# Kernel tuning notes

Hardware: AMD Instinct MI355X
Metric: run time of the kernel (lower is better)

The kernel has to match this reference:

```python
"""One layer of a hybrid decoder trunk with parallel gated token mixers.

Layer i:
  h  = RMSNorm(x)
  [q|k|v|z|xBC|dt|g_a|g_b] = h @ W_in            (one combined input projection)
  y_a = MoBA block-sparse attention (QK-norm, NoPE, top-3 past blocks + own block) -> W_o_attn
  y_b = Mamba-2 SSD mixer (causal depthwise conv on xBC, chunked scan, SiLU gate, grouped RMSNorm) -> W_o_ssm
  x  = x + (sigmoid(g_a) * y_a + sigmoid(g_b) * y_b) @ W_out
  x  = x + SwiGLU(RMSNorm(x))
  x  = x + (p[i] @ W_ple_proj) * sigmoid(RMSNorm(x) @ W_ple_gate)

Inputs: x (BATCH, SEQ, D_MODEL), p (DEPTH, BATCH, SEQ, 256), per-layer weights stacked on a leading DEPTH axis.
Output: (BATCH, SEQ, D_MODEL).
"""
import math
import jax, jax.numpy as jnp
from jax import lax
import numpy as np

D_MODEL = 1024
BATCH = 2
SEQ = 8192
DEPTH = 1

EPS = 1e-6
PLE_DIM = 256
ATTN_HEADS = 16
HEAD_DIM = 64
ATTN_WIDTH = ATTN_HEADS * HEAD_DIM
MOBA_BLOCK = 256
MOBA_TOPK = 3
Q_CHUNK = 32
SSM_INNER = 2 * D_MODEL
SSM_HEADDIM = 64
SSM_HEADS = SSM_INNER // SSM_HEADDIM
SSM_GROUPS = 4
SSM_STATE = 128
SSM_CONV = 4
SSM_CHUNK = 128
CONV_DIM = SSM_INNER + 2 * SSM_GROUPS * SSM_STATE
DT_MIN = 0.001
DT_MAX = 0.1
D_FF = -(-8 * D_MODEL // (3 * 256)) * 256
IN_SPLITS = (ATTN_WIDTH, ATTN_WIDTH, ATTN_WIDTH, SSM_INNER, CONV_DIM, SSM_HEADS, D_MODEL, D_MODEL)
IN_DIM = sum(IN_SPLITS)
IN_OFFSETS = tuple(np.cumsum(IN_SPLITS)[:-1].tolist())


def rms_norm(x, g):
    xf = x.astype(jnp.float32)
    y = xf * lax.rsqrt(jnp.mean(xf * xf, axis=-1, keepdims=True) + EPS)
    return (y * g.astype(jnp.float32)).astype(x.dtype)


def split_heads(t, b_, s):
    return t.reshape(b_, s, ATTN_HEADS, HEAD_DIM).transpose(0, 2, 1, 3)


def moba_attention(q, k, v):
    """q, k, v: (b, H, s, Dh) with q, k already RMS-normalised per head. Returns (b, H, s, Dh)."""
    b_, nh, s, dh = q.shape
    nb = -(-s // MOBA_BLOCK)
    pad = nb * MOBA_BLOCK - s
    kp = jnp.pad(k, ((0, 0), (0, 0), (0, pad), (0, 0)))
    vp = jnp.pad(v, ((0, 0), (0, 0), (0, pad), (0, 0)))
    kb = kp.reshape(b_, nh, nb, MOBA_BLOCK, dh)
    vb = vp.reshape(b_, nh, nb, MOBA_BLOCK, dh)
    k_mean = jnp.mean(kb.astype(jnp.float32), axis=3)
    topk = min(MOBA_TOPK, nb)
    scale = dh ** -0.5
    bidx = jnp.arange(b_)[:, None, None, None]
    hidx = jnp.arange(nh)[None, :, None, None]
    blk_ids = jnp.arange(nb)

    def chunk(ci):
        start = ci * Q_CHUNK
        qc = lax.dynamic_slice_in_dim(q, start, Q_CHUNK, axis=2)
        qpos = start + jnp.arange(Q_CHUNK)
        own = start // MOBA_BLOCK
        gate = jnp.einsum('bhqd,bhnd->bhqn', qc.astype(jnp.float32), k_mean)
        gate = jnp.where(blk_ids < own, gate, -jnp.inf)
        _, sel = lax.top_k(gate, topk)
        sel_ok = sel < own
        ks = kb[bidx, hidx, sel]
        vs = vb[bidx, hidx, sel]
        s_sel = jnp.einsum('bhqd,bhqtkd->bhqtk', qc, ks, preferred_element_type=jnp.float32) * scale
        s_sel = jnp.where(sel_ok[..., None], s_sel, -jnp.inf)
        ko = lax.dynamic_slice_in_dim(kp, own * MOBA_BLOCK, MOBA_BLOCK, axis=2)
        vo = lax.dynamic_slice_in_dim(vp, own * MOBA_BLOCK, MOBA_BLOCK, axis=2)
        s_own = jnp.einsum('bhqd,bhkd->bhqk', qc, ko, preferred_element_type=jnp.float32) * scale
        kpos = own * MOBA_BLOCK + jnp.arange(MOBA_BLOCK)
        s_own = jnp.where(kpos[None, :] <= qpos[:, None], s_own, -jnp.inf)
        scores = jnp.concatenate([s_sel.reshape(b_, nh, Q_CHUNK, topk * MOBA_BLOCK), s_own], axis=-1)
        probs = jax.nn.softmax(scores, axis=-1).astype(v.dtype)
        p_sel = probs[..., :topk * MOBA_BLOCK].reshape(b_, nh, Q_CHUNK, topk, MOBA_BLOCK)
        p_own = probs[..., topk * MOBA_BLOCK:]
        return (jnp.einsum('bhqtk,bhqtkd->bhqd', p_sel, vs)
                + jnp.einsum('bhqk,bhkd->bhqd', p_own, vo))

    out = lax.map(chunk, jnp.arange(s // Q_CHUNK))
    return out.transpose(1, 2, 0, 3, 4).reshape(b_, nh, s, dh)


def causal_depthwise_conv(u, w, b):
    ch = u.shape[-1]
    out = lax.conv_general_dilated(u, w[:, None, :].astype(u.dtype), (1,), [(SSM_CONV - 1, 0)],
                                   dimension_numbers=('NWC', 'WIO', 'NWC'), feature_group_count=ch)
    return out + b.astype(u.dtype)


def segsum(a):
    t = a.shape[-1]
    xr = jnp.broadcast_to(a[..., :, None], a.shape + (t,))
    xr = jnp.where(jnp.tril(jnp.ones((t, t), bool), -1), xr, 0.0)
    cs = jnp.cumsum(xr, axis=-2)
    return jnp.where(jnp.tril(jnp.ones((t, t), bool)), cs, -jnp.inf)


def ssd_chunked(xh, dt, a_head, bm, cm):
    """Mamba-2 SSD. xh (b,s,h,p), dt (b,s,h), a_head (h,), bm/cm (b,s,g,n); all float32."""
    b_, s, h, p = xh.shape
    g, n = bm.shape[-2], bm.shape[-1]
    j = h // g
    L = SSM_CHUNK
    c = s // L
    xdt = (xh * dt[..., None]).reshape(b_, c, L, g, j, p)
    a = (dt * a_head).reshape(b_, c, L, h).transpose(0, 3, 1, 2)
    a_cs = jnp.cumsum(a, axis=-1)
    bc = bm.reshape(b_, c, L, g, n)
    cc = cm.reshape(b_, c, L, g, n)
    decay_in = jnp.exp(segsum(a)).reshape(b_, g, j, c, L, L)
    cb = jnp.einsum('bclgn,bcsgn->bgcls', cc, bc)
    y_diag = jnp.einsum('bgjcls,bcsgjp->bclgjp', cb[:, :, None] * decay_in, xdt)
    w_end = jnp.exp(a_cs[..., -1:] - a_cs).transpose(0, 2, 3, 1).reshape(b_, c, L, g, j)
    chunk_states = jnp.einsum('bclgn,bclgjp->bcgjpn', bc, xdt * w_end[..., None])
    chunk_decay = jnp.exp(a_cs[..., -1]).reshape(b_, g, j, c).transpose(3, 0, 1, 2)

    def step(state, inp):
        dec, new = inp
        return state * dec[..., None, None] + new, state

    init = jnp.zeros((b_, g, j, p, n), jnp.float32)
    _, prev = lax.scan(step, init, (chunk_decay, chunk_states.transpose(1, 0, 2, 3, 4, 5)))
    prev = prev.transpose(1, 0, 2, 3, 4, 5)
    w_start = jnp.exp(a_cs).transpose(0, 2, 3, 1).reshape(b_, c, L, g, j)
    y_off = jnp.einsum('bclgn,bcgjpn->bclgjp', cc, prev) * w_start[..., None]
    return (y_diag + y_off).reshape(b_, s, h, p)


def mamba2_mixer(z, xbc, dt_raw, conv_w, conv_b, dt_bias, a_log, d_skip, norm_g):
    b_, s, _ = z.shape
    f32 = jnp.float32
    xbc = jax.nn.silu(causal_depthwise_conv(xbc, conv_w, conv_b))
    xs, bm, cm = jnp.split(xbc, [SSM_INNER, SSM_INNER + SSM_GROUPS * SSM_STATE], axis=-1)
    dt = jax.nn.softplus(dt_raw.astype(f32) + dt_bias.astype(f32))
    a_head = -jnp.exp(a_log.astype(f32))
    xh = xs.astype(f32).reshape(b_, s, SSM_HEADS, SSM_HEADDIM)
    y = ssd_chunked(xh, dt, a_head,
                    bm.astype(f32).reshape(b_, s, SSM_GROUPS, SSM_STATE),
                    cm.astype(f32).reshape(b_, s, SSM_GROUPS, SSM_STATE))
    y = y + d_skip.astype(f32)[:, None] * xh
    y = y.reshape(b_, s, SSM_INNER) * jax.nn.silu(z.astype(f32))
    y = y.reshape(b_, s, SSM_GROUPS, SSM_INNER // SSM_GROUPS)
    y = y * lax.rsqrt(jnp.mean(y * y, axis=-1, keepdims=True) + EPS)
    return (y.reshape(b_, s, SSM_INNER) * norm_g.astype(f32)).astype(z.dtype)


def setup_inputs(seed: int = 0) -> dict:
    key = jax.random.key(seed)
    ks = jax.random.split(key, 24)
    f32 = jnp.float32

    def normal(k, shape, scale):
        return jax.random.normal(k, shape, f32) * scale

    def gain(k, shape):
        return 1.0 + 0.02 * jax.random.normal(k, shape, f32)

    dt0 = jnp.exp(jax.random.uniform(ks[9], (DEPTH, SSM_HEADS), f32, math.log(DT_MIN), math.log(DT_MAX)))
    return {
        "x": normal(ks[0], (BATCH, SEQ, D_MODEL), 1.0),
        "p": normal(ks[1], (DEPTH, BATCH, SEQ, PLE_DIM), 1.0),
        "ln1_g": gain(ks[2], (DEPTH, D_MODEL)),
        "w_in": normal(ks[3], (DEPTH, D_MODEL, IN_DIM), D_MODEL ** -0.5),
        "q_norm_g": gain(ks[4], (DEPTH, HEAD_DIM)),
        "k_norm_g": gain(ks[5], (DEPTH, HEAD_DIM)),
        "w_o_attn": normal(ks[6], (DEPTH, ATTN_WIDTH, D_MODEL), ATTN_WIDTH ** -0.5),
        "conv_w": normal(ks[7], (DEPTH, SSM_CONV, CONV_DIM), SSM_CONV ** -0.5),
        "conv_b": normal(ks[8], (DEPTH, CONV_DIM), 0.02),
        "dt_bias": dt0 + jnp.log(-jnp.expm1(-dt0)),
        "a_log": jnp.log(jax.random.uniform(ks[10], (DEPTH, SSM_HEADS), f32, 1.0, 16.0)),
        "d_skip": gain(ks[11], (DEPTH, SSM_HEADS)),
        "ssm_norm_g": gain(ks[12], (DEPTH, SSM_INNER)),
        "w_o_ssm": normal(ks[13], (DEPTH, SSM_INNER, D_MODEL), SSM_INNER ** -0.5),
        "w_out": normal(ks[14], (DEPTH, D_MODEL, D_MODEL), D_MODEL ** -0.5),
        "ln2_g": gain(ks[15], (DEPTH, D_MODEL)),
        "w_gate_up": normal(ks[16], (DEPTH, D_MODEL, 2 * D_FF), D_MODEL ** -0.5),
        "w_down": normal(ks[17], (DEPTH, D_FF, D_MODEL), D_FF ** -0.5),
        "ln3_g": gain(ks[18], (DEPTH, D_MODEL)),
        "w_ple_gate": normal(ks[19], (DEPTH, D_MODEL, D_MODEL), D_MODEL ** -0.5),
        "w_ple_proj": normal(ks[20], (DEPTH, PLE_DIM, D_MODEL), PLE_DIM ** -0.5),
    }


def reference(x, p, ln1_g, w_in, q_norm_g, k_norm_g, w_o_attn, conv_w, conv_b, dt_bias, a_log,
              d_skip, ssm_norm_g, w_o_ssm, w_out, ln2_g, w_gate_up, w_down, ln3_g, w_ple_gate,
              w_ple_proj):
    b_, s, _ = x.shape
    for i in range(DEPTH):
        h = rms_norm(x, ln1_g[i])
        proj = h @ w_in[i]
        q, k, v, z, xbc, dt_raw, gate_a, gate_b = jnp.split(proj, IN_OFFSETS, axis=-1)
        qh = rms_norm(split_heads(q, b_, s), q_norm_g[i])
        kh = rms_norm(split_heads(k, b_, s), k_norm_g[i])
        vh = split_heads(v, b_, s)
        att = moba_attention(qh, kh, vh)
        y_a = att.transpose(0, 2, 1, 3).reshape(b_, s, ATTN_WIDTH) @ w_o_attn[i]
        y_b = mamba2_mixer(z, xbc, dt_raw, conv_w[i], conv_b[i], dt_bias[i], a_log[i],
                           d_skip[i], ssm_norm_g[i]) @ w_o_ssm[i]
        merged = jax.nn.sigmoid(gate_a) * y_a + jax.nn.sigmoid(gate_b) * y_b
        x = x + merged @ w_out[i]
        h2 = rms_norm(x, ln2_g[i])
        g_ff, u_ff = jnp.split(h2 @ w_gate_up[i], 2, axis=-1)
        x = x + (jax.nn.silu(g_ff) * u_ff) @ w_down[i]
        h3 = rms_norm(x, ln3_g[i])
        x = x + (p[i] @ w_ple_proj[i]) * jax.nn.sigmoid(h3 @ w_ple_gate[i])
    return x
```

## Files before the change

### kernel.hip

```cpp
#include <hip/hip_runtime.h>
#include <hip/hip_cooperative_groups.h>
#include <cstdio>
#include <cstdint>
namespace cg = cooperative_groups;
namespace pg8 {
#define PG8_LAS __attribute__((address_space(3)))
typedef unsigned short bf16_t;
typedef short bf16x8 __attribute__((ext_vector_type(8)));
typedef float f32x4 __attribute__((ext_vector_type(4)));
typedef unsigned u32x4 __attribute__((ext_vector_type(4)));
constexpr int BM = 256, BK = 64, HALF = 128, HTB = HALF * BK * 2  , STAGE_BYTES = 8 * HTB, NXCD = 8, WGM = 4;

__host__ __device__ __forceinline__ int lds_byte(int r, int c) { const int st = (r >> 4) * 2 + (c >> 5), rr = r & 15, cc = c & 31, ob = rr * 64 + cc * 2; return st * 1024 + (ob ^ (((ob >> 9) & 1) << 5)); }
__host__ __device__ __forceinline__ void stage_rc(int b, int& R, int& C) { const int st = b / 1024, sb = b % 1024, swz = sb ^ (((sb >> 9) & 1) << 5); R = (st >> 1) * 16 + swz / 64; C = (st & 1) * 32 + (swz % 64) / 2; }
__host__ __device__ __forceinline__ int perm32(int rho) { const int n = rho >> 4, i = rho & 15; return 8 * (i >> 2) + 4 * n + (i & 3); }

struct Unit { int pm, pn; };
struct Gemm { const bf16_t* A; const bf16_t* Bt; int M, N, K; };

struct StaticOrder {
    int nM, nN, nwg, G, c;
    __host__ __device__ void init(int M, int N, int G_, int c_) { nM = M / BM; nN = N / BM; nwg = nM * nN; G = G_; c = c_; }
    __host__ __device__ bool next(int i, Unit& u) const {
        const long L = (long)i * G + c; if (L >= nwg) return false;
        int wgid = (int)L; { const int q = nwg / NXCD, r = nwg % NXCD, xcd = wgid % NXCD, off = wgid / NXCD; wgid = (xcd < r ? xcd * (q + 1) : r * (q + 1) + (xcd - r) * q) + off; }
        const int nig = WGM * nN, gid = wgid / nig, fm = gid * WGM, gsz = (nM - fm) < WGM ? (nM - fm) : WGM;
        u.pm = fm + ((wgid % nig) % gsz); u.pn = (wgid % nig) / gsz; return true;
    }
    __device__ __forceinline__ void a_ready(const Unit&) const {}
    __device__ __forceinline__ void done(const Unit&) const {}
};

__device__ __forceinline__ unsigned cvt_pk_bf16(float lo, float hi) { unsigned r; asm volatile("v_cvt_pk_bf16_f32 %0, %1, %2" : "=v"(r) : "v"(lo), "v"(hi)); return r; }
typedef float f32x2 __attribute__((ext_vector_type(2)));
__device__ __forceinline__ int fresh_lane() { int l; asm volatile("v_mbcnt_lo_u32_b32 %0, -1, 0\n\tv_mbcnt_hi_u32_b32 %0, -1, %0" : "=v"(l)); return l; }
template <class Epi, class Sched, bool ALIGN_EPI = false, bool SP2 = false>
__device__ __forceinline__ void gemm_phase(PG8_LAS unsigned char* lds, const Gemm g, const Sched& S, const Epi& E, int wave_s) {
    const int lane = fresh_lane(), tid = wave_s * 64 + lane, wid = wave_s, wr = wid >> 2, wc = wid & 3, fr = lane & 15, fq = lane >> 4;
    const int K = g.K, nt = K / BK;
    unsigned voffA[2], voffB[2];
#pragma unroll
    for (int i = 0; i < 2; ++i) { int R, C; stage_rc(tid * 16 + i * 8192, R, C); const int Rb = Epi::PERM ? ((R & ~31) + perm32(R & 31)) : R;
        voffA[i] = (unsigned)(R * K + C) * 2u; voffB[i] = (unsigned)(Rb * K + C) * 2u; }
    const size_t kstep = (size_t)(BK * 2);
    const size_t hstep = (size_t)HALF * K * 2;
    const size_t tstep = 2 * hstep;
    const unsigned ldsw = (unsigned)wid * 1024u;
    const int aoff = lds_byte(wr * 64 + fr, fq * 8), boff = lds_byte(wc * 32 + fr, fq * 8);
#define PG8_SA(b, h) (((b) * 2 + (h)) * HTB)
#define PG8_SB(b, h) ((4 + (b) * 2 + (h)) * HTB)
#define PG8_STAGE(bufoff, gbase, voff) do { _Pragma("unroll") for (int _i = 0; _i < 2; ++_i) \
        __builtin_amdgcn_global_load_lds((const unsigned*)((const char*)(gbase) + (voff)[_i]), (PG8_LAS unsigned*)(lds + (bufoff) + ldsw + _i * 8192), 16, 0, 0); } while (0)
#define PG8_LDA(dst, b, h) do { _Pragma("unroll") for (int m = 0; m < 4; ++m) _Pragma("unroll") for (int k = 0; k < 2; ++k) dst[m][k] = *(const PG8_LAS bf16x8*)(lds + PG8_SA(b, h) + aoff + m * 2048 + k * 1024); } while (0)
#define PG8_LDB(dst, b, h) do { _Pragma("unroll") for (int n = 0; n < 2; ++n) _Pragma("unroll") for (int k = 0; k < 2; ++k) dst[n][k] = *(const PG8_LAS bf16x8*)(lds + PG8_SB(b, h) + boff + n * 2048 + k * 1024); } while (0)
#define PG8_MMA(ai, bj, At, Bt) do { __builtin_amdgcn_s_setprio(1); _Pragma("unroll") for (int m = 0; m < 4; ++m) _Pragma("unroll") for (int n = 0; n < 2; ++n) _Pragma("unroll") for (int k = 0; k < 2; ++k) \
        acc[ai][bj][m][n] = __builtin_amdgcn_mfma_f32_16x16x32_bf16(Bt[n][k], At[m][k], acc[ai][bj][m][n], 0, 0, 0); __builtin_amdgcn_s_setprio(0); } while (0)
#define PG8_WAIT_V(n) asm volatile("s_waitcnt vmcnt(" #n ")" ::: "memory")
#define PG8_WAIT_L(n) asm volatile("s_waitcnt lgkmcnt(" #n ")" ::: "memory")
#define PG8_BAR __builtin_amdgcn_s_barrier()
#define PG8_SCHED __builtin_amdgcn_sched_barrier(0)
    Unit cur, nxt; int ui = 0;
    if (!S.next(0, cur)) return;
    f32x4 acc[2][2][4][2];
#pragma unroll
    for (int a = 0; a < 2; ++a)
#pragma unroll
        for (int b = 0; b < 2; ++b)
#pragma unroll
            for (int m = 0; m < 4; ++m)
#pragma unroll
                for (int n = 0; n < 2; ++n) acc[a][b][m][n] = (f32x4){0.f, 0.f, 0.f, 0.f};
    bf16x8 At[4][2], B0[2][2], B1[2][2];
    const char* cA = (const char*)g.A + (size_t)cur.pm * tstep; const char* cB = (const char*)g.Bt + (size_t)cur.pn * tstep;
    S.a_ready(cur);
    if constexpr (SP2) {
        PG8_STAGE(PG8_SB(0, 0), cB, voffB); PG8_STAGE(PG8_SB(0, 1), cB + hstep, voffB); PG8_STAGE(PG8_SA(0, 0), cA, voffA); PG8_STAGE(PG8_SA(0, 1), cA + hstep, voffA);
        if (wr == 1) PG8_BAR;
        PG8_WAIT_V(2); PG8_BAR;
        PG8_STAGE(PG8_SB(1, 0), cB + kstep, voffB); PG8_STAGE(PG8_SA(1, 0), cA + kstep, voffA); PG8_STAGE(PG8_SB(1, 1), cB + hstep + kstep, voffB);
        PG8_WAIT_V(6); PG8_BAR;
    } else {
        PG8_STAGE(PG8_SB(0, 0), cB, voffB); PG8_STAGE(PG8_SA(0, 0), cA, voffA); PG8_STAGE(PG8_SB(0, 1), cB + hstep, voffB); PG8_STAGE(PG8_SA(0, 1), cA + hstep, voffA);
        if (wr == 1) PG8_BAR;
        PG8_WAIT_V(4); PG8_BAR;
        PG8_STAGE(PG8_SB(1, 0), cB + kstep, voffB); PG8_STAGE(PG8_SA(1, 0), cA + kstep, voffA); PG8_STAGE(PG8_SB(1, 1), cB + hstep + kstep, voffB);
        PG8_WAIT_V(6); PG8_BAR;
    }
    for (;;) {
        const bool has_next = S.next(ui + 1, nxt);
        const char* nA = has_next ? (const char*)g.A + (size_t)nxt.pm * tstep : cA; const char* nB = has_next ? (const char*)g.Bt + (size_t)nxt.pn * tstep : cB;
        for (int t = 0; t < nt; t += 2) {
            const bool last = (t == nt - 2);
            const char* a1 = cA + (size_t)(t + 1) * kstep;
            const char* a2 = last ? nA : cA + (size_t)(t + 2) * kstep; const char* b2 = last ? nB : cB + (size_t)(t + 2) * kstep;
            const char* a3 = a2 + kstep; const char* b3 = b2 + kstep;
            if (last && has_next) S.a_ready(nxt);
            if constexpr (SP2) {
            PG8_LDB(B0, 0, 0); PG8_LDB(B1, 0, 1); PG8_SCHED; PG8_LDA(At, 0, 0); PG8_STAGE(PG8_SA(1, 1), a1 + hstep, voffA);
            PG8_WAIT_V(8); PG8_WAIT_L(0); PG8_BAR; PG8_MMA(0, 0, At, B0); PG8_MMA(0, 1, At, B1); PG8_BAR; PG8_SCHED;
            PG8_LDA(At, 0, 1); PG8_STAGE(PG8_SB(0, 0), b2, voffB); PG8_STAGE(PG8_SB(0, 1), b2 + hstep, voffB); PG8_STAGE(PG8_SA(0, 0), a2, voffA);
            PG8_WAIT_V(8); PG8_WAIT_L(0); PG8_BAR; PG8_MMA(1, 0, At, B0); PG8_MMA(1, 1, At, B1); PG8_BAR; PG8_SCHED;
            PG8_LDB(B0, 1, 0); PG8_LDB(B1, 1, 1); PG8_SCHED; PG8_LDA(At, 1, 0); PG8_STAGE(PG8_SA(0, 1), a2 + hstep, voffA);
            PG8_WAIT_V(8); PG8_WAIT_L(0); PG8_BAR; PG8_MMA(0, 0, At, B0); PG8_MMA(0, 1, At, B1); PG8_BAR; PG8_SCHED;
            PG8_LDA(At, 1, 1); PG8_STAGE(PG8_SB(1, 0), b3, voffB); PG8_STAGE(PG8_SB(1, 1), b3 + hstep, voffB); PG8_STAGE(PG8_SA(1, 0), a3, voffA);
            PG8_WAIT_V(8); PG8_WAIT_L(0); PG8_BAR; PG8_MMA(1, 0, At, B0); PG8_MMA(1, 1, At, B1); PG8_BAR; PG8_SCHED;
            } else {
            PG8_LDB(B0, 0, 0); PG8_SCHED; PG8_LDA(At, 0, 0); PG8_STAGE(PG8_SA(1, 1), a1 + hstep, voffA);
            PG8_WAIT_L(8); PG8_BAR; PG8_WAIT_L(0); PG8_MMA(0, 0, At, B0); PG8_BAR; PG8_SCHED;
            PG8_LDB(B1, 0, 1); PG8_STAGE(PG8_SB(0, 0), b2, voffB);
            PG8_BAR; PG8_WAIT_L(0); PG8_MMA(0, 1, At, B1); PG8_BAR;
            PG8_LDA(At, 0, 1); PG8_STAGE(PG8_SA(0, 0), a2, voffA);
            PG8_BAR; PG8_WAIT_L(0); PG8_MMA(1, 0, At, B0); PG8_BAR; PG8_SCHED;
            PG8_STAGE(PG8_SB(0, 1), b2 + hstep, voffB);
            PG8_WAIT_V(6); PG8_BAR; PG8_MMA(1, 1, At, B1); PG8_BAR;
            PG8_LDB(B0, 1, 0); PG8_SCHED; PG8_LDA(At, 1, 0); PG8_STAGE(PG8_SA(0, 1), a2 + hstep, voffA);
            PG8_WAIT_L(8); PG8_BAR; PG8_WAIT_L(0); PG8_MMA(0, 0, At, B0); PG8_BAR; PG8_SCHED;
            PG8_LDB(B1, 1, 1); PG8_STAGE(PG8_SB(1, 0), b3, voffB);
            PG8_BAR; PG8_WAIT_L(0); PG8_MMA(0, 1, At, B1); PG8_BAR;
            PG8_LDA(At, 1, 1); PG8_STAGE(PG8_SA(1, 0), a3, voffA);
            PG8_BAR; PG8_WAIT_L(0); PG8_MMA(1, 0, At, B0); PG8_BAR; PG8_SCHED;
            PG8_STAGE(PG8_SB(1, 1), b3 + hstep, voffB);
            PG8_WAIT_V(6); PG8_BAR; PG8_MMA(1, 1, At, B1); PG8_BAR;
            }
        }
        if constexpr (ALIGN_EPI) { if (wr == 0) PG8_BAR; }
        if constexpr (!Epi::AFTER_DRAIN) { E(acc, cur, wr, wc, fr, fq); S.done(cur); }
        if (!has_next) break;
#pragma unroll
        for (int a = 0; a < 2; ++a)
#pragma unroll
            for (int b = 0; b < 2; ++b)
#pragma unroll
                for (int m = 0; m < 4; ++m)
#pragma unroll
                    for (int n = 0; n < 2; ++n) acc[a][b][m][n] = (f32x4){0.f, 0.f, 0.f, 0.f};
        cur = nxt; cA = nA; cB = nB; ++ui;
        if constexpr (ALIGN_EPI) { if (wr == 1) PG8_BAR; }
    }
    PG8_WAIT_V(0);
    if constexpr (!ALIGN_EPI) { if (wr == 0) PG8_BAR; }
    PG8_BAR;
    if constexpr (Epi::AFTER_DRAIN) { E.fused(acc, cur, wr, wc, fr, fq, lds, wid, lane); S.done(cur); }
#undef PG8_SA
#undef PG8_SB
#undef PG8_STAGE
#undef PG8_LDA
#undef PG8_LDB
#undef PG8_MMA
#undef PG8_WAIT_V
#undef PG8_WAIT_L
#undef PG8_BAR
#undef PG8_SCHED
}
}

constexpr int BATCH = 2, SEQ = 8192, DM = 1024, M = BATCH * SEQ;
constexpr int NH = 16, HD = 64, BLK = 256, NBLK = SEQ / BLK;
constexpr int SSM_IN = 2048, SSM_H = 32, SSM_P = 64, SSM_G = 4, SSM_N = 128, CONVD = 3072;
constexpr int DFF = 2816, PLE = 256, IN_DIM = 10272;
constexpr float EPS = 1e-6f;
constexpr int NWAVES = 8, NTHR = 512;

#define GAS __attribute__((address_space(1)))
#define LAS __attribute__((address_space(3)))
typedef unsigned short bf16;
typedef unsigned v4u __attribute__((ext_vector_type(4)));
typedef float f32x4 __attribute__((ext_vector_type(4)));
typedef short bf16x8 __attribute__((ext_vector_type(8)));
#define LDS_WAIT() asm volatile("s_waitcnt lgkmcnt(0)" ::: "memory")

__device__ __forceinline__ float bf2f(unsigned short b) { return __uint_as_float(((unsigned)b) << 16); }
__device__ __forceinline__ unsigned f2bf(float f) { unsigned u = __float_as_uint(f); return (u + 0x7fffu + ((u >> 16) & 1u)) >> 16; }
typedef __bf16 bf16x2_t __attribute__((ext_vector_type(2))); typedef float f32x2_t __attribute__((ext_vector_type(2)));
__device__ __forceinline__ unsigned pk2(float lo, float hi) { f32x2_t v = {lo, hi}; bf16x2_t b = __builtin_convertvector(v, bf16x2_t); return __builtin_bit_cast(unsigned, b); }
__device__ __forceinline__ float wave_sum(float v) {
#pragma unroll
    for (int o = 1; o < 64; o <<= 1) v += __shfl_xor(v, o);
    return v;
}
__device__ __forceinline__ float sigm(float x) { return __builtin_amdgcn_rcpf(1.f + __builtin_amdgcn_exp2f(x * -1.4426950408889634f)); }
__device__ __forceinline__ float siluf(float x) { return x * sigm(x); }

constexpr size_t MiB = 1u << 20;
constexpr size_t WS_R1 = 0, WS_KMEAN = 254 * MiB  , WS_R2P = 1 * MiB, WS_R3P = 2 * MiB, WS_DT = 3 * MiB;
constexpr size_t WS_BAR = 640 * 1024, BAR_BYTES = 32768;
constexpr size_t WS_WIN = 5 * MiB;
constexpr size_t WS_WOA = 26 * MiB, WS_WOS = 28 * MiB;
constexpr size_t WS_Q = 32 * MiB, WS_K = 64 * MiB, WS_V = 96 * MiB;
constexpr size_t WS_Z = 64 * MiB;
constexpr size_t WS_XBC = 128 * MiB;
constexpr size_t WS_WOUT = 224 * MiB, WS_WGU = 226 * MiB, WS_WDN = 237 * MiB, WS_WPG = 243 * MiB, WS_WPP = 245 * MiB, WS_PB = 246 * MiB;
constexpr size_t WS_GA = 128 * MiB, WS_GB = 160 * MiB;
constexpr size_t WS_X1B = 192 * MiB;
constexpr size_t WS_ACT = 32 * MiB, WS_X2B = 160 * MiB, WS_PP = 128 * MiB;
constexpr size_t WS_TAIL = 254 * MiB + 512 * 1024;
constexpr size_t WS_END = 256 * MiB;
constexpr size_t OUT_XB = 0;

namespace ep {
using pg8::bf16_t; using pg8::Unit; using pg8::u32x4; using pg8::cvt_pk_bf16;
__device__ __forceinline__ u32x4 pack8(f32x4 a, f32x4 b) { u32x4 w; w.x = pk2(a[0], a[1]); w.y = pk2(a[2], a[3]); w.z = pk2(b[0], b[1]); w.w = pk2(b[2], b[3]); return w; }
__device__ __forceinline__ uint2 pack8_fp8(f32x4 a, f32x4 b) { int w0 = 0, w1 = 0;
    w0 = __builtin_amdgcn_cvt_pk_fp8_f32(a[0], a[1], w0, false); w0 = __builtin_amdgcn_cvt_pk_fp8_f32(a[2], a[3], w0, true);
    w1 = __builtin_amdgcn_cvt_pk_fp8_f32(b[0], b[1], w1, false); w1 = __builtin_amdgcn_cvt_pk_fp8_f32(b[2], b[3], w1, true); return make_uint2((unsigned)w0, (unsigned)w1); }
__device__ __forceinline__ void unpack8(u32x4 w, f32x4& a, f32x4& b) {
    a[0] = __uint_as_float(w.x << 16); a[1] = __uint_as_float(w.x & 0xffff0000u); a[2] = __uint_as_float(w.y << 16); a[3] = __uint_as_float(w.y & 0xffff0000u);
    b[0] = __uint_as_float(w.z << 16); b[1] = __uint_as_float(w.z & 0xffff0000u); b[2] = __uint_as_float(w.w << 16); b[3] = __uint_as_float(w.w & 0xffff0000u); }
__device__ __forceinline__ float dot4(f32x4 v) { return (v[0] * v[0] + v[1] * v[1]) + (v[2] * v[2] + v[3] * v[3]); }

template <int ACT> struct EpiAct {
    static constexpr bool PERM = true, AFTER_DRAIN = false;
    bf16_t* O; int ldc; const float* rs; int split_tiles; size_t split_stride;
    __device__ __forceinline__ void operator()(const f32x4 (&acc)[2][2][4][2], const Unit& u, int wr, int wc, int fr, int fq) const {
        int pn = u.pn; bf16_t* base = O; if (split_tiles) { const int t = pn / split_tiles; base += (size_t)t * split_stride; pn -= t * split_tiles; }
        const int row0 = u.pm * 256 + wr * 64 + fr, col0 = pn * 256 + wc * 32 + 8 * fq;
        float sv[8];
#pragma unroll
        for (int i = 0; i < 8; ++i) sv[i] = rs ? rs[row0 + (i >> 2) * 128 + (i & 3) * 16] : 1.f;
        asm volatile("" ::: "memory");
#pragma unroll
        for (int ai = 0; ai < 2; ++ai)
// ... 847 lines not shown
    unsigned sum, cnt, mine, sp = 0u;
    for (;;) {
        sum = 0u; cnt = 0u; mine = 0u;
#pragma unroll
        for (unsigned j = 0; j < 16; ++j) { const unsigned c = xb_ld(&bar[XB_XCNT(j)]); sum += c; cnt += (c > 0u) ? 1u : 0u; mine = (j == x) ? c : mine; }
        if (sum == G) break;
        __builtin_amdgcn_s_sleep(1);
        if ((++sp & 255u) == 0u) { if (xb_ld(&bar[XB_TMO])) break; if (sp > XB_SPIN_CAP) { atomicAdd(&bar[XB_TMO], 1u); break; } }
    }
    nloc = mine > 0u ? mine : 1u; nx = cnt > 0u ? cnt : 1u;
}

__device__ __forceinline__ void xcd_barrier(const XcdBarrier& b) {
    asm volatile("s_waitcnt vmcnt(0)" ::: "memory");
    __syncthreads();
    if (b.w == 0 && pg8::fresh_lane() == 0) {
        unsigned* bar = b.bar;
        __builtin_amdgcn_s_waitcnt(0);
        unsigned nloc = b.st[0], nx = b.st[1];
        if (nloc == 0u) { xcd_barrier_complete(bar, b.x, nloc, nx); b.st[0] = nloc; b.st[1] = nx; }
        const unsigned old = xb_add(&bar[XB_XSUB(b.x)], 1u);
        const unsigned gen = old / nloc;
        if (old + 1u == (gen + 1u) * nloc) {
            __builtin_amdgcn_fence(__ATOMIC_RELEASE, "agent");
            asm volatile("s_waitcnt vmcnt(0)" ::: "memory");
            const unsigned og = xb_add(&bar[XB_TOP], 1u);
            const unsigned tg = og / nx;
            if (og + 1u == (tg + 1u) * nx) xb_add(&bar[XB_TOPGEN], 1u);
            else XB_SPIN(xb_ld(&bar[XB_TOPGEN]) == tg, bar);
            __builtin_amdgcn_fence(__ATOMIC_ACQUIRE, "agent");
            xb_add(&bar[XB_XGEN(b.x)], 1u);
            asm volatile("s_waitcnt vmcnt(0)" ::: "memory");
        } else {
            XB_SPIN(xb_ld(&bar[XB_XGEN(b.x)]) == gen, bar);
            __builtin_amdgcn_fence(__ATOMIC_ACQUIRE, "agent");
            asm volatile("s_waitcnt vmcnt(0)" ::: "memory");
        }
    }
    __syncthreads();
}


template <int K> __device__ __forceinline__ void xcd_local_barrier(const XcdBarrier& b) {
    asm volatile("s_waitcnt vmcnt(0)" ::: "memory");
    __syncthreads();
    if (b.w == 0 && pg8::fresh_lane() == 0) {
        unsigned* cnt = b.bar + 3456 + 64 * b.x;
        __builtin_amdgcn_s_waitcnt(0);
        (void)xb_add(cnt, 1u);
        XB_SPIN(xb_ld(cnt) < 32u * (unsigned)(K + 1), b.bar);
        __builtin_amdgcn_fence(__ATOMIC_ACQUIRE, "agent");
        asm volatile("s_waitcnt vmcnt(0)" ::: "memory");
    }
    __syncthreads();
}

constexpr int LDS_BYTES = 163840;
__global__ void __launch_bounds__(NTHR, 2) mk_fwd(Args a) {
    cg::grid_group grid = cg::this_grid();
    extern __shared__ __attribute__((aligned(16))) unsigned char lds_raw[];
    LAS unsigned char* lds = (LAS unsigned char*)lds_raw;
    const int tid = threadIdx.x, lane = tid & 63, wave = __builtin_amdgcn_readfirstlane(tid >> 6);
    const int G = gridDim.x, gw = blockIdx.x * NWAVES + wave, NGW = G * NWAVES;
    unsigned char* ws = a.ws;
    const pg8::bf16_t* XB = (const pg8::bf16_t*)((const unsigned char*)a.out + OUT_XB);
    const pg8::bf16_t* WIN = (const pg8::bf16_t*)(ws + WS_WIN);
    float* R1 = (float*)(ws + WS_R1);

    volatile LAS unsigned* MISC = (volatile LAS unsigned*)(lds + 163584);
    if (tid < 64) MISC[tid] = 0u;
    __syncthreads();
    const XcdBarrier bar = xcd_barrier_post((unsigned*)(ws + WS_BAR), MISC + 8, wave);
    grid.sync();
#define GSYNC() xcd_barrier(bar)
#define T0() (wave == 0 && pg8::fresh_lane() == 0)
#define XLOCAL() (__builtin_amdgcn_readfirstlane((int)MISC[11]) != 0)
    p0_prologue(a, lds, gw, NGW, wave, lane);
    if (T0()) __hip_atomic_store((unsigned*)(ws + WS_BAR + 18432) + blockIdx.x, bar.x + 1u, __ATOMIC_RELAXED, __HIP_MEMORY_SCOPE_AGENT);
    GSYNC();
    if (T0()) { bool ok = (gridDim.x == 256) && (MISC[8] == 32u);
        for (int j = 0; j < 32 && ok; ++j) ok = __hip_atomic_load((unsigned*)(ws + WS_BAR + 18432) + (blockIdx.x & 7) + 8 * j, __ATOMIC_RELAXED, __HIP_MEMORY_SCOPE_AGENT) == bar.x + 1u;
        if (!ok) __hip_atomic_store((unsigned*)(ws + WS_BAR + 20480), 1u, __ATOMIC_RELAXED, __HIP_MEMORY_SCOPE_AGENT); }
    dt_phase(a, lds, 0, wave, 0);
    { pg8::Gemm g{WIN + (size_t)2048 * DM, XB, DM, M, DM}; pg8::StaticOrder S; S.init(DM, M, G, (int)blockIdx.x);
      ep::EpiVt E{(pg8::bf16_t*)(ws + WS_V), R1};
      pg8::gemm_phase<ep::EpiVt, pg8::StaticOrder, true, true>(lds, g, S, E, wave); }
    { pg8::Gemm g{XB, WIN, M, 2048, DM}; pg8::StaticOrder S; S.init(M, 2048, G, (int)blockIdx.x);
      ep::EpiQKV E{(pg8::bf16_t*)(ws + WS_Q), (pg8::bf16_t*)(ws + WS_K), (pg8::bf16_t*)(ws + WS_V), R1, a.in[I_GQ], a.in[I_GK], (float*)(ws + WS_KMEAN)};
      pg8::gemm_phase<ep::EpiQKV, pg8::StaticOrder, true, true>(lds, g, S, E, wave); }
    { pg8::Gemm g{XB, WIN + (size_t)3072 * DM, M, 3072, DM}; pg8::StaticOrder S; S.init(M, 3072, G, (int)blockIdx.x);
      ep::EpiAct<0> E{(pg8::bf16_t*)(ws + WS_XBC), 3072, R1, 0, 0};
      pg8::gemm_phase<ep::EpiAct<0>, pg8::StaticOrder, true, true>(lds, g, S, E, wave); }
    GSYNC();
    if (T0()) MISC[11] = __hip_atomic_load((unsigned*)(ws + WS_BAR + 20480), __ATOMIC_RELAXED, __HIP_MEMORY_SCOPE_AGENT) == 0u ? 1u : 0u;
    __syncthreads();
    attn_mfma(a, lds, 0, wave, 0, (bf16*)(ws + WS_Q), XLOCAL() && gridDim.x == 256, (unsigned*)(ws + WS_BAR) + 5632 + 64 * (blockIdx.x & 7));
    ssd_s1(a, lds, 0, wave, 0);
    GSYNC();
    ssd_s2(a, wave * 64 + pg8::fresh_lane());
    { pg8::Gemm g{XB, WIN + (size_t)6144 * DM, M, 2048, DM}; pg8::StaticOrder S; S.init(M, 2048, G, (int)blockIdx.x);
      ep::EpiAct<1> E{(pg8::bf16_t*)(ws + WS_Z), 2048, R1, 0, 0};
      pg8::gemm_phase<ep::EpiAct<1>, pg8::StaticOrder, true, true>(lds, g, S, E, wave); }
    GSYNC();
    ssd_s3(a, lds, 0, wave, 0);
    GSYNC();
    { pg8::Gemm g{XB, WIN + (size_t)8192 * DM, M, DM, DM}; pg8::StaticOrder S; S.init(M, DM, G, (int)blockIdx.x);
      ep::EpiAct<2> E{(pg8::bf16_t*)(ws + WS_GA), 1024, R1, 0, 0};
      pg8::gemm_phase<ep::EpiAct<2>, pg8::StaticOrder, true, true>(lds, g, S, E, wave); }
    { pg8::Gemm g{XB, WIN + (size_t)9216 * DM, M, DM, DM}; pg8::StaticOrder S; S.init(M, DM, G, (int)blockIdx.x);
      ep::EpiAct<2> E{(pg8::bf16_t*)(ws + WS_GB), 1024, R1, 0, 0};
      pg8::gemm_phase<ep::EpiAct<2>, pg8::StaticOrder, true, true>(lds, g, S, E, wave); }
    { pg8::Gemm g{(const pg8::bf16_t*)(ws + WS_Q), (const pg8::bf16_t*)(ws + WS_WOA), M, DM, DM}; pg8::StaticOrder S; S.init(M, DM, G, (int)blockIdx.x);
      ep::EpiGate1 E{(pg8::bf16_t*)(ws + WS_GA)};
      pg8::gemm_phase<ep::EpiGate1, pg8::StaticOrder, true, true>(lds, g, S, E, wave); }
    { pg8::Gemm g{(const pg8::bf16_t*)(ws + WS_Z), (const pg8::bf16_t*)(ws + WS_WOS), M, DM, SSM_IN}; pg8::StaticOrder S; S.init(M, DM, G, (int)blockIdx.x);
      ep::EpiGate2 E{(pg8::bf16_t*)(ws + WS_GA), (const pg8::bf16_t*)(ws + WS_GB)};
      pg8::gemm_phase<ep::EpiGate2, pg8::StaticOrder, true, true>(lds, g, S, E, wave); }
    if (XLOCAL()) xcd_local_barrier<0>(bar); else GSYNC();
    { pg8::Gemm g{(const pg8::bf16_t*)(ws + WS_GA), (const pg8::bf16_t*)(ws + WS_WOUT), M, DM, DM}; pg8::StaticOrder S; S.init(M, DM, G, (int)blockIdx.x);
      ep::EpiRes<false> E{a.in[I_X], (pg8::bf16_t*)(ws + WS_X1B), (float*)(ws + WS_R2P)};
      pg8::gemm_phase<ep::EpiRes<false>, pg8::StaticOrder, true, true>(lds, g, S, E, wave); }
    GSYNC();
    { pg8::Gemm g{(const pg8::bf16_t*)(ws + WS_X1B), (const pg8::bf16_t*)(ws + WS_WGU), M, 2 * DFF, DM}; pg8::StaticOrder S; S.init(M, 2 * DFF, G, (int)blockIdx.x);
      ep::EpiSwiGLU E{(pg8::bf16_t*)(ws + WS_ACT), (const float*)(ws + WS_R2P)};
      pg8::gemm_phase<ep::EpiSwiGLU, pg8::StaticOrder, true, true>(lds, g, S, E, wave); }
    { pg8::Gemm g{(const pg8::bf16_t*)(ws + WS_PB), (const pg8::bf16_t*)(ws + WS_WPP), M, DM, PLE}; pg8::StaticOrder S;
      if (G == 256) S.init(M, DM, 128, (int)blockIdx.x >= 128 ? (int)blockIdx.x - 128 : 4096); else S.init(M, DM, G, (int)blockIdx.x);
      ep::EpiAct<0> E{(pg8::bf16_t*)(ws + WS_PP), 1024, nullptr, 0, 0};
      pg8::gemm_phase<ep::EpiAct<0>, pg8::StaticOrder, true, true>(lds, g, S, E, wave); }
    if (XLOCAL()) xcd_local_barrier<1>(bar); else GSYNC();
    { pg8::Gemm g{(const pg8::bf16_t*)(ws + WS_ACT), (const pg8::bf16_t*)(ws + WS_WDN), M, DM, DFF}; pg8::StaticOrder S; S.init(M, DM, G, (int)blockIdx.x);
      ep::EpiRes<true> E{(const void*)(ws + WS_X1B), (pg8::bf16_t*)(ws + WS_X2B), (float*)(ws + WS_R3P)};
      pg8::gemm_phase<ep::EpiRes<true>, pg8::StaticOrder, true, true>(lds, g, S, E, wave); }
    if (XLOCAL()) xcd_local_barrier<2>(bar); else GSYNC();
    { pg8::Gemm g{(const pg8::bf16_t*)(ws + WS_X2B), (const pg8::bf16_t*)(ws + WS_WPG), M, DM, DM}; pg8::StaticOrder S; S.init(M, DM, G, (int)blockIdx.x);
      ep::EpiPle E{a.out, (const pg8::bf16_t*)(ws + WS_X2B), (const pg8::bf16_t*)(ws + WS_PP), (const float*)(ws + WS_R3P)};
      pg8::gemm_phase<ep::EpiPle, pg8::StaticOrder, true, true>(lds, g, S, E, wave); }
}

extern "C" void kernel_launch(void* const* d_in, const int* in_sizes, int n_in, void* d_out, int out_size, void* d_ws, size_t ws_size, hipStream_t stream) {
    static int grid = 0;
    if (grid == 0) {
        if (n_in != 21 || out_size != M * DM || ws_size < WS_END) { fprintf(stderr, "kernel_launch: unexpected problem (n_in %d out %d ws %zu); nothing launched\n", n_in, out_size, ws_size); grid = -1; return; }
        int dev = 0, cus = 0, per_cu = 0;
        if (hipGetDevice(&dev) != hipSuccess || hipDeviceGetAttribute(&cus, hipDeviceAttributeMultiprocessorCount, dev) != hipSuccess) { grid = -1; return; }
        if (hipFuncSetAttribute((const void*)mk_fwd, hipFuncAttributeMaxDynamicSharedMemorySize, LDS_BYTES) != hipSuccess) { fprintf(stderr, "kernel_launch: hipFuncSetAttribute failed\n"); grid = -1; return; }
        if (hipOccupancyMaxActiveBlocksPerMultiprocessor(&per_cu, (const void*)mk_fwd, NTHR, LDS_BYTES) != hipSuccess || per_cu < 1) { fprintf(stderr, "kernel_launch: occupancy query says %d blocks/CU\n", per_cu); grid = -1; return; }
        grid = cus;
        (void)hipGetLastError();
    }
    if (grid < 0) return;
    if (hipMemsetAsync((char*)d_ws + WS_BAR, 0, BAR_BYTES, stream) != hipSuccess) { fprintf(stderr, "kernel_launch: memset failed\n"); return; }
    Args a{};
    for (int i = 0; i < 21; ++i) a.in[i] = (const float*)d_in[i];
    a.out = (float*)d_out; a.ws = (unsigned char*)d_ws;
    void* args[] = {&a};
    hipError_t e = hipLaunchCooperativeKernel((const void*)mk_fwd, dim3(grid), dim3(NTHR), args, LDS_BYTES, stream);
    if (e != hipSuccess) fprintf(stderr, "cooperative launch failed: %s (grid %d)\n", hipGetErrorString(e), grid);
}
```

Measured before the change: 1.147 ms.

## Chain consecutive GEMM phases so the next GEMM's first tiles prefetch during the previous

Adds CHAIN_IN/CHAIN_OUT modes to the persistent GEMM routine. The last tile loop of one GEMM now stages the first K-tiles of the next GEMM's first unit instead of idling, and the next GEMM skips its prologue. This is applied to the three input-projection GEMMs and to the three gate/output GEMMs, removing pipeline drain and refill bubbles between back-to-back phases that share no dependency. It also caps the grid at 256 and hides the PLE K constant from the compiler. The risk is correctness subtlety in LDS buffer reuse across epilogues.

```diff
diff --git a/kernel.hip b/kernel.hip
--- a/kernel.hip
+++ b/kernel.hip
@@ -21,7 +21,7 @@
 struct StaticOrder {
     int nM, nN, nwg, G, c;
     __host__ __device__ void init(int M, int N, int G_, int c_) { nM = M / BM; nN = N / BM; nwg = nM * nN; G = G_; c = c_; }
-    __host__ __device__ bool next(int i, Unit& u) const {
+    __host__ __device__ __forceinline__ bool next(int i, Unit& u) const {
         const long L = (long)i * G + c; if (L >= nwg) return false;
         int wgid = (int)L; { const int q = nwg / NXCD, r = nwg % NXCD, xcd = wgid % NXCD, off = wgid / NXCD; wgid = (xcd < r ? xcd * (q + 1) : r * (q + 1) + (xcd - r) * q) + off; }
         const int nig = WGM * nN, gid = wgid / nig, fm = gid * WGM, gsz = (nM - fm) < WGM ? (nM - fm) : WGM;
@@ -34,8 +34,9 @@
 __device__ __forceinline__ unsigned cvt_pk_bf16(float lo, float hi) { unsigned r; asm volatile("v_cvt_pk_bf16_f32 %0, %1, %2" : "=v"(r) : "v"(lo), "v"(hi)); return r; }
 typedef float f32x2 __attribute__((ext_vector_type(2)));
 __device__ __forceinline__ int fresh_lane() { int l; asm volatile("v_mbcnt_lo_u32_b32 %0, -1, 0\n\tv_mbcnt_hi_u32_b32 %0, -1, %0" : "=v"(l)); return l; }
-template <class Epi, class Sched, bool ALIGN_EPI = false, bool SP2 = false>
-__device__ __forceinline__ void gemm_phase(PG8_LAS unsigned char* lds, const Gemm g, const Sched& S, const Epi& E, int wave_s) {
+template <class Epi, class Sched, bool ALIGN_EPI = false, bool SP2 = false, bool CHAIN_IN = false, bool CHAIN_OUT = false>
+__device__ __forceinline__ void gemm_phase(PG8_LAS unsigned char* lds, const Gemm g, const Sched& S, const Epi& E, int wave_s, const char* chA = nullptr, const char* chB = nullptr) {
+    static_assert(!(CHAIN_IN || CHAIN_OUT) || (ALIGN_EPI && SP2 && !Epi::AFTER_DRAIN), "chained calls: ALIGN_EPI + SP2 only");
     const int lane = fresh_lane(), tid = wave_s * 64 + lane, wid = wave_s, wr = wid >> 2, wc = wid & 3, fr = lane & 15, fq = lane >> 4;
     const int K = g.K, nt = K / BK;
     unsigned voffA[2], voffB[2];
@@ -72,6 +73,7 @@
                 for (int n = 0; n < 2; ++n) acc[a][b][m][n] = (f32x4){0.f, 0.f, 0.f, 0.f};
     bf16x8 At[4][2], B0[2][2], B1[2][2];
     const char* cA = (const char*)g.A + (size_t)cur.pm * tstep; const char* cB = (const char*)g.Bt + (size_t)cur.pn * tstep;
+    if constexpr (!CHAIN_IN) {
     S.a_ready(cur);
     if constexpr (SP2) {
         PG8_STAGE(PG8_SB(0, 0), cB, voffB); PG8_STAGE(PG8_SB(0, 1), cB + hstep, voffB); PG8_STAGE(PG8_SA(0, 0), cA, voffA); PG8_STAGE(PG8_SA(0, 1), cA + hstep, voffA);
@@ -86,9 +88,10 @@
         PG8_STAGE(PG8_SB(1, 0), cB + kstep, voffB); PG8_STAGE(PG8_SA(1, 0), cA + kstep, voffA); PG8_STAGE(PG8_SB(1, 1), cB + hstep + kstep, voffB);
         PG8_WAIT_V(6); PG8_BAR;
     }
+    }
     for (;;) {
         const bool has_next = S.next(ui + 1, nxt);
-        const char* nA = has_next ? (const char*)g.A + (size_t)nxt.pm * tstep : cA; const char* nB = has_next ? (const char*)g.Bt + (size_t)nxt.pn * tstep : cB;
+        const char* nA = has_next ? (const char*)g.A + (size_t)nxt.pm * tstep : CHAIN_OUT ? chA : cA; const char* nB = has_next ? (const char*)g.Bt + (size_t)nxt.pn * tstep : CHAIN_OUT ? chB : cB;
         for (int t = 0; t < nt; t += 2) {
             const bool last = (t == nt - 2);
             const char* a1 = cA + (size_t)(t + 1) * kstep;
@@ -137,6 +140,7 @@
         cur = nxt; cA = nA; cB = nB; ++ui;
         if constexpr (ALIGN_EPI) { if (wr == 1) PG8_BAR; }
     }
+    if constexpr (CHAIN_OUT) { if (wr == 1) PG8_BAR; return; }
     PG8_WAIT_V(0);
     if constexpr (!ALIGN_EPI) { if (wr == 0) PG8_BAR; }
     PG8_BAR;
@@ -1150,15 +1154,21 @@
         for (int j = 0; j < 32 && ok; ++j) ok = __hip_atomic_load((unsigned*)(ws + WS_BAR + 18432) + (blockIdx.x & 7) + 8 * j, __ATOMIC_RELAXED, __HIP_MEMORY_SCOPE_AGENT) == bar.x + 1u;
         if (!ok) __hip_atomic_store((unsigned*)(ws + WS_BAR + 20480), 1u, __ATOMIC_RELAXED, __HIP_MEMORY_SCOPE_AGENT); }
     dt_phase(a, lds, 0, wave, 0);
-    { pg8::Gemm g{WIN + (size_t)2048 * DM, XB, DM, M, DM}; pg8::StaticOrder S; S.init(DM, M, G, (int)blockIdx.x);
-      ep::EpiVt E{(pg8::bf16_t*)(ws + WS_V), R1};
-      pg8::gemm_phase<ep::EpiVt, pg8::StaticOrder, true, true>(lds, g, S, E, wave); }
-    { pg8::Gemm g{XB, WIN, M, 2048, DM}; pg8::StaticOrder S; S.init(M, 2048, G, (int)blockIdx.x);
-      ep::EpiQKV E{(pg8::bf16_t*)(ws + WS_Q), (pg8::bf16_t*)(ws + WS_K), (pg8::bf16_t*)(ws + WS_V), R1, a.in[I_GQ], a.in[I_GK], (float*)(ws + WS_KMEAN)};
-      pg8::gemm_phase<ep::EpiQKV, pg8::StaticOrder, true, true>(lds, g, S, E, wave); }
-    { pg8::Gemm g{XB, WIN + (size_t)3072 * DM, M, 3072, DM}; pg8::StaticOrder S; S.init(M, 3072, G, (int)blockIdx.x);
-      ep::EpiAct<0> E{(pg8::bf16_t*)(ws + WS_XBC), 3072, R1, 0, 0};
-      pg8::gemm_phase<ep::EpiAct<0>, pg8::StaticOrder, true, true>(lds, g, S, E, wave); }
+    {
+        using SO = pg8::StaticOrder;
+        const pg8::Gemm g1{WIN + (size_t)2048 * DM, XB, DM, M, DM}; SO S1; S1.init(DM, M, G, (int)blockIdx.x);
+        const pg8::Gemm g2{XB, WIN, M, 2048, DM}; SO S2; S2.init(M, 2048, G, (int)blockIdx.x);
+        const pg8::Gemm g3{XB, WIN + (size_t)3072 * DM, M, 3072, DM}; SO S3; S3.init(M, 3072, G, (int)blockIdx.x);
+        pg8::Unit u2, u3; (void)S2.next(0, u2); (void)S3.next(0, u3);
+        const char* a2 = (const char*)g2.A + (size_t)u2.pm * 512 * DM; const char* b2 = (const char*)g2.Bt + (size_t)u2.pn * 512 * DM;
+        const char* a3 = (const char*)g3.A + (size_t)u3.pm * 512 * DM; const char* b3 = (const char*)g3.Bt + (size_t)u3.pn * 512 * DM;
+        const ep::EpiVt E1{(pg8::bf16_t*)(ws + WS_V), R1};
+        const ep::EpiQKV E2{(pg8::bf16_t*)(ws + WS_Q), (pg8::bf16_t*)(ws + WS_K), (pg8::bf16_t*)(ws + WS_V), R1, a.in[I_GQ], a.in[I_GK], (float*)(ws + WS_KMEAN)};
+        const ep::EpiAct<0> E3{(pg8::bf16_t*)(ws + WS_XBC), 3072, R1, 0, 0};
+        pg8::gemm_phase<ep::EpiVt, SO, true, true, false, true>(lds, g1, S1, E1, wave, a2, b2);
+        pg8::gemm_phase<ep::EpiQKV, SO, true, true, true, true>(lds, g2, S2, E2, wave, a3, b3);
+        pg8::gemm_phase<ep::EpiAct<0>, SO, true, true, true, false>(lds, g3, S3, E3, wave);
+    }
     GSYNC();
     if (T0()) MISC[11] = __hip_atomic_load((unsigned*)(ws + WS_BAR + 20480), __ATOMIC_RELAXED, __HIP_MEMORY_SCOPE_AGENT) == 0u ? 1u : 0u;
     __syncthreads();
@@ -1172,15 +1182,14 @@
     GSYNC();
     ssd_s3(a, lds, 0, wave, 0);
     GSYNC();
-    { pg8::Gemm g{XB, WIN + (size_t)8192 * DM, M, DM, DM}; pg8::StaticOrder S; S.init(M, DM, G, (int)blockIdx.x);
-      ep::EpiAct<2> E{(pg8::bf16_t*)(ws + WS_GA), 1024, R1, 0, 0};
-      pg8::gemm_phase<ep::EpiAct<2>, pg8::StaticOrder, true, true>(lds, g, S, E, wave); }
-    { pg8::Gemm g{XB, WIN + (size_t)9216 * DM, M, DM, DM}; pg8::StaticOrder S; S.init(M, DM, G, (int)blockIdx.x);
-      ep::EpiAct<2> E{(pg8::bf16_t*)(ws + WS_GB), 1024, R1, 0, 0};
-      pg8::gemm_phase<ep::EpiAct<2>, pg8::StaticOrder, true, true>(lds, g, S, E, wave); }
-    { pg8::Gemm g{(const pg8::bf16_t*)(ws + WS_Q), (const pg8::bf16_t*)(ws + WS_WOA), M, DM, DM}; pg8::StaticOrder S; S.init(M, DM, G, (int)blockIdx.x);
-      ep::EpiGate1 E{(pg8::bf16_t*)(ws + WS_GA)};
-      pg8::gemm_phase<ep::EpiGate1, pg8::StaticOrder, true, true>(lds, g, S, E, wave); }
+    {   using SO = pg8::StaticOrder; SO S; S.init(M, DM, G, (int)blockIdx.x);
+        const pg8::Gemm g1{XB, WIN + (size_t)8192 * DM, M, DM, DM}, g2{XB, WIN + (size_t)9216 * DM, M, DM, DM}, g3{(const pg8::bf16_t*)(ws + WS_Q), (const pg8::bf16_t*)(ws + WS_WOA), M, DM, DM};
+        pg8::Unit u0; (void)S.next(0, u0);
+        const ep::EpiAct<2> E1{(pg8::bf16_t*)(ws + WS_GA), 1024, R1, 0, 0}, E2{(pg8::bf16_t*)(ws + WS_GB), 1024, R1, 0, 0}; const ep::EpiGate1 E3{(pg8::bf16_t*)(ws + WS_GA)};
+        pg8::gemm_phase<ep::EpiAct<2>, SO, true, true, false, true>(lds, g1, S, E1, wave, (const char*)g2.A + (size_t)u0.pm * 512 * DM, (const char*)g2.Bt + (size_t)u0.pn * 512 * DM);
+        pg8::gemm_phase<ep::EpiAct<2>, SO, true, true, true, true>(lds, g2, S, E2, wave, (const char*)g3.A + (size_t)u0.pm * 512 * DM, (const char*)g3.Bt + (size_t)u0.pn * 512 * DM);
+        pg8::gemm_phase<ep::EpiGate1, SO, true, true, true, false>(lds, g3, S, E3, wave);
+    }
     { pg8::Gemm g{(const pg8::bf16_t*)(ws + WS_Z), (const pg8::bf16_t*)(ws + WS_WOS), M, DM, SSM_IN}; pg8::StaticOrder S; S.init(M, DM, G, (int)blockIdx.x);
       ep::EpiGate2 E{(pg8::bf16_t*)(ws + WS_GA), (const pg8::bf16_t*)(ws + WS_GB)};
       pg8::gemm_phase<ep::EpiGate2, pg8::StaticOrder, true, true>(lds, g, S, E, wave); }
@@ -1192,7 +1201,8 @@
     { pg8::Gemm g{(const pg8::bf16_t*)(ws + WS_X1B), (const pg8::bf16_t*)(ws + WS_WGU), M, 2 * DFF, DM}; pg8::StaticOrder S; S.init(M, 2 * DFF, G, (int)blockIdx.x);
       ep::EpiSwiGLU E{(pg8::bf16_t*)(ws + WS_ACT), (const float*)(ws + WS_R2P)};
       pg8::gemm_phase<ep::EpiSwiGLU, pg8::StaticOrder, true, true>(lds, g, S, E, wave); }
-    { pg8::Gemm g{(const pg8::bf16_t*)(ws + WS_PB), (const pg8::bf16_t*)(ws + WS_WPP), M, DM, PLE}; pg8::StaticOrder S;
+    { int kple = PLE; asm volatile("" : "+s"(kple));
+      pg8::Gemm g{(const pg8::bf16_t*)(ws + WS_PB), (const pg8::bf16_t*)(ws + WS_WPP), M, DM, kple}; pg8::StaticOrder S;
       if (G == 256) S.init(M, DM, 128, (int)blockIdx.x >= 128 ? (int)blockIdx.x - 128 : 4096); else S.init(M, DM, G, (int)blockIdx.x);
       ep::EpiAct<0> E{(pg8::bf16_t*)(ws + WS_PP), 1024, nullptr, 0, 0};
       pg8::gemm_phase<ep::EpiAct<0>, pg8::StaticOrder, true, true>(lds, g, S, E, wave); }
@@ -1214,7 +1224,7 @@
         if (hipGetDevice(&dev) != hipSuccess || hipDeviceGetAttribute(&cus, hipDeviceAttributeMultiprocessorCount, dev) != hipSuccess) { grid = -1; return; }
         if (hipFuncSetAttribute((const void*)mk_fwd, hipFuncAttributeMaxDynamicSharedMemorySize, LDS_BYTES) != hipSuccess) { fprintf(stderr, "kernel_launch: hipFuncSetAttribute failed\n"); grid = -1; return; }
         if (hipOccupancyMaxActiveBlocksPerMultiprocessor(&per_cu, (const void*)mk_fwd, NTHR, LDS_BYTES) != hipSuccess || per_cu < 1) { fprintf(stderr, "kernel_launch: occupancy query says %d blocks/CU\n", per_cu); grid = -1; return; }
-        grid = cus;
+        grid = cus < 256 ? cus : 256;
         (void)hipGetLastError();
     }
     if (grid < 0) return;
```

Measured after the change: 1.142 ms (median of 2 runs). No clear change (-0.5%).
